# Performance work log

Measured on AMD Instinct MI355X. Metric: run time of the kernel, lower is better.

Reference implementation:

```python
"""One inference step of a 2-layer hybrid streaming encoder trunk (Hymba-style parallel head groups).

Each layer: x += W_out[ retention_group(n) || shortconv_group(n) ] with n = RMSNorm(x), where both
head groups read slices of ONE combined input projection of n; then x += SqReLU-MLP(RMSNorm(x)).
A final RMSNorm is applied. Retention is multi-scale per-head exponential decay (RetNet), computed in
its chunkwise-recurrent form (chunks of CHUNK frames, scan over chunks) with rotary q/k and a
per-head group norm + swish output gate. The short-conv group computes B * conv3(C * h) with a causal
depthwise width-3 convolution.

Inputs:
  x_prompt   (BATCH, SEQ, D_MODEL)            first SEQ frames of BATCH new streams, positions 0..SEQ-1
  x_sample   (DEC_BATCH, DEC_SEQ, D_MODEL)     next frames of running streams, positions PAST_LEN..PAST_LEN+DEC_SEQ-1
  state_ret  (DEPTH, DEC_BATCH, N_RET_HEADS, RET_HEAD_DIM, RET_HEAD_DIM)  retention state after PAST_LEN frames
  state_conv (DEPTH, DEC_BATCH, CONV_K-1, CONV_WIDTH)   last 2 conv-input rows (C*h) of the past
  weights (stacked over DEPTH where per-layer).
Returns tuple:
  (y_prompt         (BATCH, SEQ, D_MODEL),
   y_sample         (DEC_BATCH, DEC_SEQ, D_MODEL),
   new_ret_prompt   (DEPTH, BATCH, N_RET_HEADS, RET_HEAD_DIM, RET_HEAD_DIM),
   new_conv_prompt  (DEPTH, BATCH, CONV_K-1, CONV_WIDTH),
   new_ret_sample   (DEPTH, DEC_BATCH, N_RET_HEADS, RET_HEAD_DIM, RET_HEAD_DIM),
   new_conv_sample  (DEPTH, DEC_BATCH, CONV_K-1, CONV_WIDTH))
"""
import jax, jax.numpy as jnp
from jax import lax

D_MODEL = 1024
BATCH = 8
SEQ = 4096
DEPTH = 2
DEC_BATCH = 16
DEC_SEQ = 16
PAST_LEN = 2048

CHUNK = 64
MIX_WIDTH = D_MODEL
RET_WIDTH = MIX_WIDTH // 2
CONV_WIDTH = MIX_WIDTH - RET_WIDTH
N_RET_HEADS = 4
RET_HEAD_DIM = RET_WIDTH // N_RET_HEADS
CONV_K = 3
D_FF = 4 * D_MODEL
ROPE_BASE = 10000.0
RMS_EPS = 1e-6
GN_EPS = 1e-5
IN_COLS = 4 * RET_WIDTH + 3 * CONV_WIDTH
SPLITS = [RET_WIDTH, 2 * RET_WIDTH, 3 * RET_WIDTH, 4 * RET_WIDTH,
          4 * RET_WIDTH + CONV_WIDTH, 4 * RET_WIDTH + 2 * CONV_WIDTH]


def rms_norm(x, w):
    xf = x.astype(jnp.float32)
    y = xf * lax.rsqrt(jnp.mean(xf * xf, axis=-1, keepdims=True) + RMS_EPS)
    return (y * w.astype(jnp.float32)).astype(x.dtype)


def retention_log_decay():
    return jnp.log(1.0 - jnp.exp2(-5.0 - jnp.arange(N_RET_HEADS, dtype=jnp.float32)))


def rope(x, pos):
    half = RET_HEAD_DIM // 2
    inv = ROPE_BASE ** (-jnp.arange(half, dtype=jnp.float32) / half)
    ang = pos.astype(jnp.float32)[:, None] * inv[None, :]
    cos = jnp.cos(ang)[None, :, None, :]
    sin = jnp.sin(ang)[None, :, None, :]
    x1, x2 = x[..., :half], x[..., half:]
    return jnp.concatenate([x1 * cos - x2 * sin, x1 * sin + x2 * cos], axis=-1)


def retention_chunkwise(q, k, v, r0, chunk):
    """o_n = sum_{m<=n} gamma^(n-m) (q_n . k_m) v_m, via chunkwise recurrence.
    q, k, v (B, L, H, d) float32; r0 (B, H, d, d). Returns o (B, L, H, d), final state."""
    b, l, h, d = q.shape
    nc = l // chunk

    def to_chunks(t):
        return t.reshape(b, nc, chunk, h, d).transpose(1, 0, 3, 2, 4)

    lg = retention_log_decay()
    idx = jnp.arange(chunk, dtype=jnp.float32)
    diff = idx[:, None] - idx[None, :]
    causal = diff >= 0
    dmat = jnp.where(causal[None], jnp.exp(jnp.where(causal, diff, 0.0)[None] * lg[:, None, None]), 0.0)
    q_dec = jnp.exp((idx[None, :] + 1.0) * lg[:, None])
    k_dec = jnp.exp((chunk - 1.0 - idx[None, :]) * lg[:, None])
    chunk_dec = jnp.exp(chunk * lg)

    def step(r, qkv):
        qc, kc, vc = qkv
        s = jnp.einsum('bhnd,bhmd->bhnm', qc, kc) * dmat[None]
        o = (jnp.einsum('bhnm,bhmv->bhnv', s, vc)
             + jnp.einsum('bhnd,bhdv->bhnv', qc * q_dec[None, :, :, None], r))
        r = (r * chunk_dec[None, :, None, None]
             + jnp.einsum('bhmd,bhmv->bhdv', kc * k_dec[None, :, :, None], vc))
        return r, o

    r_final, o = lax.scan(step, r0, (to_chunks(q), to_chunks(k), to_chunks(v)))
    o = o.transpose(1, 0, 3, 2, 4).reshape(b, l, h, d)
    return o, r_final


def hybrid_layer(x, pos, r0, conv_buf, chunk, ln1_w, w_in, conv_w, ret_norm_w, w_out,
                 ln2_w, w_up, w_down):
    b, l, _ = x.shape
    n = rms_norm(x, ln1_w)
    proj = n @ w_in
    q, k, v, g, gate_b, gate_c, hc = jnp.split(proj, SPLITS, axis=-1)

    shp = (b, l, N_RET_HEADS, RET_HEAD_DIM)
    qf = rope(q.reshape(shp).astype(jnp.float32), pos)
    kf = rope(k.reshape(shp).astype(jnp.float32), pos) * (RET_HEAD_DIM ** -0.5)
    vf = v.reshape(shp).astype(jnp.float32)
    o, r_new = retention_chunkwise(qf, kf, vf, r0.astype(jnp.float32), chunk)
    mu = jnp.mean(o, axis=-1, keepdims=True)
    oc = o - mu
    o = oc * lax.rsqrt(jnp.mean(oc * oc, axis=-1, keepdims=True) + GN_EPS)
    o = o.reshape(b, l, RET_WIDTH) * ret_norm_w.astype(jnp.float32)
    ret_out = (jax.nn.silu(g.astype(jnp.float32)) * o).astype(x.dtype)

    u = gate_c * hc
    padded = jnp.concatenate([conv_buf.astype(u.dtype), u], axis=1)
    z = padded[:, 0:l] * conv_w[:, 0]
    for j in range(1, CONV_K):
        z = z + padded[:, j:j + l] * conv_w[:, j]
    conv_out = gate_b * z
    new_buf = padded[:, l:]

    x = x + jnp.concatenate([ret_out, conv_out], axis=-1) @ w_out

    h2 = rms_norm(x, ln2_w)
    x = x + jnp.square(jax.nn.relu(h2 @ w_up)) @ w_down
    return x, r_new, new_buf


def setup_inputs(seed: int = 0) -> dict:
    key = jax.random.key(seed)
    ks = jax.random.split(key, 13)
    f32 = jnp.float32
    nrm = jax.random.normal
    return {
        "x_prompt": nrm(ks[0], (BATCH, SEQ, D_MODEL), f32),
        "x_sample": nrm(ks[1], (DEC_BATCH, DEC_SEQ, D_MODEL), f32),
        "state_ret": 0.1 * nrm(ks[2], (DEPTH, DEC_BATCH, N_RET_HEADS, RET_HEAD_DIM, RET_HEAD_DIM), f32),
        "state_conv": nrm(ks[3], (DEPTH, DEC_BATCH, CONV_K - 1, CONV_WIDTH), f32),
        "ln1_w": 1.0 + 0.02 * nrm(ks[4], (DEPTH, D_MODEL), f32),
        "w_in": nrm(ks[5], (DEPTH, D_MODEL, IN_COLS), f32) * D_MODEL ** -0.5,
        "conv_w": nrm(ks[6], (DEPTH, CONV_WIDTH, CONV_K), f32) * CONV_K ** -0.5,
        "ret_norm_w": 1.0 + 0.02 * nrm(ks[7], (DEPTH, RET_WIDTH), f32),
        "w_out": nrm(ks[8], (DEPTH, MIX_WIDTH, D_MODEL), f32) * MIX_WIDTH ** -0.5,
        "ln2_w": 1.0 + 0.02 * nrm(ks[9], (DEPTH, D_MODEL), f32),
        "w_mlp_up": nrm(ks[10], (DEPTH, D_MODEL, D_FF), f32) * D_MODEL ** -0.5,
        "w_mlp_down": nrm(ks[11], (DEPTH, D_FF, D_MODEL), f32) * D_FF ** -0.5,
        "ln_f_w": 1.0 + 0.02 * nrm(ks[12], (D_MODEL,), f32),
    }


def reference(x_prompt, x_sample, state_ret, state_conv, ln1_w, w_in, conv_w, ret_norm_w,
              w_out, ln2_w, w_mlp_up, w_mlp_down, ln_f_w):
    b_p, l_p, _ = x_prompt.shape
    b_s, l_s, _ = x_sample.shape
    pos_p = jnp.arange(l_p)
    pos_s = PAST_LEN + jnp.arange(l_s)
    chunk_p = min(CHUNK, l_p)
    chunk_s = l_s

    xp, xs = x_prompt, x_sample
    ret_p, conv_p, ret_s, conv_s = [], [], [], []
    for i in range(DEPTH):
        r0_p = jnp.zeros((b_p, N_RET_HEADS, RET_HEAD_DIM, RET_HEAD_DIM), jnp.float32)
        buf0_p = jnp.zeros((b_p, CONV_K - 1, CONV_WIDTH), x_prompt.dtype)
        xp, rp, bp = hybrid_layer(xp, pos_p, r0_p, buf0_p, chunk_p, ln1_w[i], w_in[i], conv_w[i],
                                  ret_norm_w[i], w_out[i], ln2_w[i], w_mlp_up[i], w_mlp_down[i])
        xs, rs, bs = hybrid_layer(xs, pos_s, state_ret[i], state_conv[i], chunk_s, ln1_w[i], w_in[i],
                                  conv_w[i], ret_norm_w[i], w_out[i], ln2_w[i], w_mlp_up[i],
                                  w_mlp_down[i])
        ret_p.append(rp)
        conv_p.append(bp)
        ret_s.append(rs)
        conv_s.append(bs)

    y_prompt = rms_norm(xp, ln_f_w)
    y_sample = rms_norm(xs, ln_f_w)
    new_ret_prompt = jnp.stack(ret_p).astype(state_ret.dtype)
    new_conv_prompt = jnp.stack(conv_p).astype(state_conv.dtype)
    new_ret_sample = jnp.stack(ret_s).astype(state_ret.dtype)
    new_conv_sample = jnp.stack(conv_s).astype(state_conv.dtype)
    return (y_prompt, y_sample, new_ret_prompt, new_conv_prompt, new_ret_sample, new_conv_sample)
```

## Files before the change

### kernel.hip

```cpp
#include <hip/hip_runtime.h>
#include <hip/hip_cooperative_groups.h>
#include <cstdio>
#include <cstdint>
namespace cg = cooperative_groups;
namespace pg8 {
#define PG8_LAS __attribute__((address_space(3)))
typedef unsigned short bf16_t;
typedef short bf16x8 __attribute__((ext_vector_type(8)));
typedef float f32x4 __attribute__((ext_vector_type(4)));
typedef unsigned u32x4 __attribute__((ext_vector_type(4)));
constexpr int BM = 256, BK = 64, HALF = 128, HTB = HALF * BK * 2  , STAGE_BYTES = 8 * HTB, NXCD = 8, WGM = 8;

__host__ __device__ __forceinline__ int lds_byte(int r, int c) { const int st = (r >> 4) * 2 + (c >> 5), rr = r & 15, cc = c & 31, ob = rr * 64 + cc * 2; return st * 1024 + (ob ^ (((ob >> 9) & 1) << 5)); }
__host__ __device__ __forceinline__ void stage_rc(int b, int& R, int& C) { const int st = b / 1024, sb = b % 1024, swz = sb ^ (((sb >> 9) & 1) << 5); R = (st >> 1) * 16 + swz / 64; C = (st & 1) * 32 + (swz % 64) / 2; }
__host__ __device__ __forceinline__ int perm32(int rho) { const int n = rho >> 4, i = rho & 15; return 8 * (i >> 2) + 4 * n + (i & 3); }

struct Unit { int pm, pn, idx; };
struct Gemm { const bf16_t* A; const bf16_t* Bt; int M, N, K, Kloop; };

struct StaticOrder {
    int nM, nN, nwg, G, c;
    __host__ __device__ __forceinline__ void init(int M, int N, int G_, int c_) { nM = M / BM; nN = N / BM; nwg = nM * nN; G = G_; c = c_; }
    __host__ __device__ __forceinline__ void map(int L, int& pm, int& pn) const {
        int wgid = L; { const int q = nwg / NXCD, r = nwg % NXCD, xcd = wgid % NXCD, off = wgid / NXCD; wgid = (xcd < r ? xcd * (q + 1) : r * (q + 1) + (xcd - r) * q) + off; }
// ... 173 lines not shown
    __syncthreads();
}
struct SliceOrder {
    int first, nN, c;
    __device__ __forceinline__ bool next(int i, Unit& u) const { const int idx = c - first; u.pm = MP / BM; u.pn = idx; u.idx = 0; return i == 0 && idx >= 0 && idx < nN; }
    __device__ __forceinline__ void a_ready(const Unit&) const {}
    __device__ __forceinline__ void done(const Unit&) const {}
};
template <class E, int NSL> struct SplitEpi {
    static constexpr bool PERM = E::PERM, AFTER_DRAIN = false;
    E e; float* part; unsigned* cnt; unsigned* tmo; int slice;
    __device__ __forceinline__ void operator()(f32x4 (&acc)[2][2][4][2], const Unit& u, int wr, int wc, int fr, int fq) const {
        constexpr int NG = 8 / NSL;
        const int wid = wr * 4 + wc, lane = fq * 16 + fr;
        f32x4* base = (f32x4*)part + (size_t)(u.pn * 8 + wid) * 32 * 64 + lane;
        const size_t sstride = (size_t)16 * 8 * 32 * 64;
        f32x4* dst = base + (size_t)slice * sstride;
#pragma unroll
        for (int q = 0; q < 32; ++q) asm volatile("global_store_dwordx4 %0, %1, off sc1\n\ts_nop 2" :: "v"(dst + q * 64), "v"(acc[q >> 4][(q >> 3) & 1][(q >> 1) & 3][q & 1]) : "memory");
        asm volatile("s_waitcnt vmcnt(0)" ::: "memory");
        unsigned* cw = cnt + u.pn * 8 + wid;
        if (lane == 0) __hip_atomic_fetch_add(cw, 1u, __ATOMIC_RELAXED, __HIP_MEMORY_SCOPE_AGENT);
        { unsigned sp = 0u;
          while ((unsigned)__builtin_amdgcn_readfirstlane((int)__hip_atomic_load(cw, __ATOMIC_RELAXED, __HIP_MEMORY_SCOPE_AGENT)) < (unsigned)NSL) {
              __builtin_amdgcn_s_sleep(1);
              if (++sp > (1u << 20)) { if (lane == 0) __hip_atomic_store(tmo, 1u, __ATOMIC_RELAXED, __HIP_MEMORY_SCOPE_AGENT); break; }
          } }
        __builtin_amdgcn_fence(__ATOMIC_ACQUIRE, "agent");
#pragma unroll
        for (int s = 0; s < NSL; ++s) {
            if (slice != s) continue;
            f32x4 sum[NG][4];
#pragma unroll
            for (int gi = 0; gi < NG; ++gi)
#pragma unroll
                for (int p = 0; p < 4; ++p) sum[gi][p] = (f32x4){0.f, 0.f, 0.f, 0.f};
#pragma unroll
            for (int sb = 0; sb < NSL; sb += 4) {
                f32x4 t[4][NG][4];
#pragma unroll
                for (int sl = sb; sl < sb + 4; ++sl)
#pragma unroll
                    for (int gi = 0; gi < NG; ++gi)
#pragma unroll
                        for (int p = 0; p < 4; ++p) {
                            const int g = s * NG + gi, ai = g >> 2, m = g & 3, bj = p >> 1, n = p & 1, q = ((ai * 2 + bj) * 4 + m) * 2 + n;
                            if (sl != s) t[sl - sb][gi][p] = base[(size_t)sl * sstride + q * 64];
                        }
#pragma unroll
                for (int sl = sb; sl < sb + 4; ++sl)
#pragma unroll
                    for (int gi = 0; gi < NG; ++gi)
#pragma unroll
                        for (int p = 0; p < 4; ++p) {
                            const int g = s * NG + gi, ai = g >> 2, m = g & 3, bj = p >> 1, n = p & 1;
                            sum[gi][p] += (sl == s) ? acc[ai][bj][m][n] : t[sl - sb][gi][p];
                        }
                asm volatile("" ::: "memory");
            }
#pragma unroll
            for (int gi = 0; gi < NG; ++gi)
#pragma unroll
                for (int p = 0; p < 4; ++p) { const int g = s * NG + gi; acc[g >> 2][p >> 1][g & 3][p & 1] = sum[gi][p]; }
            e(acc, u, wr, wc, fr, fq, ((1u << NG) - 1u) << (s * NG));
        }
    }
};
template <class Epi, class Sched, bool ALIGN_EPI = false, bool SP2 = false>
__device__ __forceinline__ void gemm_phase(PG8_LAS unsigned char* lds, const Gemm g, const Sched& S, const Epi& E) {
    int tid_o = threadIdx.x; asm volatile("" : "+v"(tid_o));
    const int tid = tid_o, wid = __builtin_amdgcn_readfirstlane(tid >> 6), lane = tid & 63, wr = wid >> 2, wc = wid & 3, fr = lane & 15, fq = lane >> 4;
    const int K = g.K, nt = g.Kloop / BK;
    unsigned voffA[2], voffB[2];
#pragma unroll
    for (int i = 0; i < 2; ++i) { int R, C; stage_rc(tid * 16 + i * 8192, R, C); const int Rb = Epi::PERM ? ((R & ~31) + perm32(R & 31)) : R;
        voffA[i] = (unsigned)(R * K + C) * 2u; voffB[i] = (unsigned)(Rb * K + C) * 2u; }
    const size_t kstep = (size_t)(BK * 2);
    const size_t hstep = (size_t)HALF * K * 2;
    const size_t tstep = 2 * hstep;
    const unsigned ldsw = (unsigned)wid * 1024u;
    const int aoff = lds_byte(wr * 64 + fr, fq * 8), boff = lds_byte(wc * 32 + fr, fq * 8);
#define PG8_SA(b, h) (((b) * 2 + (h)) * HTB)
#define PG8_SB(b, h) ((4 + (b) * 2 + (h)) * HTB)
#define PG8_STAGE(bufoff, gbase, voff) do { _Pragma("unroll") for (int _i = 0; _i < 2; ++_i) \
        __builtin_amdgcn_global_load_lds((const unsigned*)((const char*)(gbase) + (voff)[_i]), (PG8_LAS unsigned*)(lds + (bufoff) + ldsw + _i * 8192), 16, 0, 0); } while (0)
#define PG8_LDA(dst, b, h) do { _Pragma("unroll") for (int m = 0; m < 4; ++m) _Pragma("unroll") for (int k = 0; k < 2; ++k) dst[m][k] = *(const PG8_LAS bf16x8*)(lds + PG8_SA(b, h) + aoff + m * 2048 + k * 1024); } while (0)
#define PG8_LDB(dst, b, h) do { _Pragma("unroll") for (int n = 0; n < 2; ++n) _Pragma("unroll") for (int k = 0; k < 2; ++k) dst[n][k] = *(const PG8_LAS bf16x8*)(lds + PG8_SB(b, h) + boff + n * 2048 + k * 1024); } while (0)
#define PG8_MMA(ai, bj, At, Bt) do { __builtin_amdgcn_s_setprio(1); _Pragma("unroll") for (int m = 0; m < 4; ++m) _Pragma("unroll") for (int n = 0; n < 2; ++n) _Pragma("unroll") for (int k = 0; k < 2; ++k) \
        acc[ai][bj][m][n] = __builtin_amdgcn_mfma_f32_16x16x32_bf16(Bt[n][k], At[m][k], acc[ai][bj][m][n], 0, 0, 0); __builtin_amdgcn_s_setprio(0); } while (0)
#define PG8_WAIT_V(n) asm volatile("s_waitcnt vmcnt(" #n ")" ::: "memory")
#define PG8_WAIT_L(n) asm volatile("s_waitcnt lgkmcnt(" #n ")" ::: "memory")
#define PG8_BAR __builtin_amdgcn_s_barrier()
#define PG8_SCHED __builtin_amdgcn_sched_barrier(0)
    Unit cur, nxt; int ui = 0;
    if (!S.next(0, cur)) return;
    f32x4 acc[2][2][4][2];
#pragma unroll
    for (int a = 0; a < 2; ++a)
#pragma unroll
        for (int b = 0; b < 2; ++b)
#pragma unroll
            for (int m = 0; m < 4; ++m)
#pragma unroll
                for (int n = 0; n < 2; ++n) acc[a][b][m][n] = (f32x4){0.f, 0.f, 0.f, 0.f};
    bf16x8 At[4][2], B0[2][2], B1[2][2];
    const char* cA = (const char*)g.A + (size_t)cur.pm * tstep; const char* cB = (const char*)g.Bt + (size_t)cur.pn * tstep;
    S.a_ready(cur);
    if constexpr (SP2) {
        PG8_STAGE(PG8_SB(0, 0), cB, voffB); PG8_STAGE(PG8_SB(0, 1), cB + hstep, voffB); PG8_STAGE(PG8_SA(0, 0), cA, voffA); PG8_STAGE(PG8_SA(0, 1), cA + hstep, voffA);
        if (wr == 1) PG8_BAR;
        PG8_WAIT_V(2); PG8_BAR;
        PG8_STAGE(PG8_SB(1, 0), cB + kstep, voffB); PG8_STAGE(PG8_SA(1, 0), cA + kstep, voffA); PG8_STAGE(PG8_SB(1, 1), cB + hstep + kstep, voffB);
        PG8_WAIT_V(6); PG8_BAR;
    } else {
        PG8_STAGE(PG8_SB(0, 0), cB, voffB); PG8_STAGE(PG8_SA(0, 0), cA, voffA); PG8_STAGE(PG8_SB(0, 1), cB + hstep, voffB); PG8_STAGE(PG8_SA(0, 1), cA + hstep, voffA);
        if (wr == 1) PG8_BAR;
        PG8_WAIT_V(4); PG8_BAR;
        PG8_STAGE(PG8_SB(1, 0), cB + kstep, voffB); PG8_STAGE(PG8_SA(1, 0), cA + kstep, voffA); PG8_STAGE(PG8_SB(1, 1), cB + hstep + kstep, voffB);
        PG8_WAIT_V(6); PG8_BAR;
    }
    for (;;) {
        const bool has_next = S.next(ui + 1, nxt);
        const char* nA = has_next ? (const char*)g.A + (size_t)nxt.pm * tstep : cA; const char* nB = has_next ? (const char*)g.Bt + (size_t)nxt.pn * tstep : cB;
        for (int t = 0; t < nt; t += 2) {
            const bool last = (t == nt - 2);
            const char* a1 = cA + (size_t)(t + 1) * kstep;
            const char* a2 = last ? nA : cA + (size_t)(t + 2) * kstep; const char* b2 = last ? nB : cB + (size_t)(t + 2) * kstep;
            const char* a3 = a2 + kstep; const char* b3 = b2 + kstep;
            if (last && has_next) S.a_ready(nxt);
            if constexpr (SP2) {
            PG8_LDB(B0, 0, 0); PG8_LDB(B1, 0, 1); PG8_SCHED; PG8_LDA(At, 0, 0); PG8_STAGE(PG8_SA(1, 1), a1 + hstep, voffA);
            PG8_WAIT_V(8); PG8_WAIT_L(0); PG8_BAR; PG8_MMA(0, 0, At, B0); PG8_MMA(0, 1, At, B1); PG8_BAR; PG8_SCHED;
            PG8_LDA(At, 0, 1); PG8_STAGE(PG8_SB(0, 0), b2, voffB); PG8_STAGE(PG8_SB(0, 1), b2 + hstep, voffB); PG8_STAGE(PG8_SA(0, 0), a2, voffA);
            PG8_WAIT_V(8); PG8_WAIT_L(0); PG8_BAR; PG8_MMA(1, 0, At, B0); PG8_MMA(1, 1, At, B1); PG8_BAR; PG8_SCHED;
            PG8_LDB(B0, 1, 0); PG8_LDB(B1, 1, 1); PG8_SCHED; PG8_LDA(At, 1, 0); PG8_STAGE(PG8_SA(0, 1), a2 + hstep, voffA);
            PG8_WAIT_V(8); PG8_WAIT_L(0); PG8_BAR; PG8_MMA(0, 0, At, B0); PG8_MMA(0, 1, At, B1); PG8_BAR; PG8_SCHED;
            PG8_LDA(At, 1, 1); PG8_STAGE(PG8_SB(1, 0), b3, voffB); PG8_STAGE(PG8_SB(1, 1), b3 + hstep, voffB); PG8_STAGE(PG8_SA(1, 0), a3, voffA);
            PG8_WAIT_V(8); PG8_WAIT_L(0); PG8_BAR; PG8_MMA(1, 0, At, B0); PG8_MMA(1, 1, At, B1); PG8_BAR; PG8_SCHED;
            } else {
            PG8_LDB(B0, 0, 0); PG8_SCHED; PG8_LDA(At, 0, 0); PG8_STAGE(PG8_SA(1, 1), a1 + hstep, voffA);
            PG8_WAIT_L(8); PG8_BAR; PG8_WAIT_L(0); PG8_MMA(0, 0, At, B0); PG8_BAR; PG8_SCHED;
            PG8_LDB(B1, 0, 1); PG8_STAGE(PG8_SB(0, 0), b2, voffB);
            PG8_BAR; PG8_WAIT_L(0); PG8_MMA(0, 1, At, B1); PG8_BAR;
            PG8_LDA(At, 0, 1); PG8_STAGE(PG8_SA(0, 0), a2, voffA);
            PG8_BAR; PG8_WAIT_L(0); PG8_MMA(1, 0, At, B0); PG8_BAR; PG8_SCHED;
            PG8_STAGE(PG8_SB(0, 1), b2 + hstep, voffB);
            PG8_WAIT_V(6); PG8_BAR; PG8_MMA(1, 1, At, B1); PG8_BAR;
            PG8_LDB(B0, 1, 0); PG8_SCHED; PG8_LDA(At, 1, 0); PG8_STAGE(PG8_SA(0, 1), a2 + hstep, voffA);
            PG8_WAIT_L(8); PG8_BAR; PG8_WAIT_L(0); PG8_MMA(0, 0, At, B0); PG8_BAR; PG8_SCHED;
            PG8_LDB(B1, 1, 1); PG8_STAGE(PG8_SB(1, 0), b3, voffB);
            PG8_BAR; PG8_WAIT_L(0); PG8_MMA(0, 1, At, B1); PG8_BAR;
            PG8_LDA(At, 1, 1); PG8_STAGE(PG8_SA(1, 0), a3, voffA);
            PG8_BAR; PG8_WAIT_L(0); PG8_MMA(1, 0, At, B0); PG8_BAR; PG8_SCHED;
            PG8_STAGE(PG8_SB(1, 1), b3 + hstep, voffB);
            PG8_WAIT_V(6); PG8_BAR; PG8_MMA(1, 1, At, B1); PG8_BAR;
            }
        }
        if constexpr (ALIGN_EPI) { if (wr == 0) PG8_BAR; }
        if constexpr (!Epi::AFTER_DRAIN) { E(acc, cur, wr, wc, fr, fq); S.done(cur); }
        if (!has_next) break;
#pragma unroll
        for (int a = 0; a < 2; ++a)
#pragma unroll
            for (int b = 0; b < 2; ++b)
#pragma unroll
                for (int m = 0; m < 4; ++m)
#pragma unroll
                    for (int n = 0; n < 2; ++n) acc[a][b][m][n] = (f32x4){0.f, 0.f, 0.f, 0.f};
        cur = nxt; cA = nA; cB = nB; ++ui;
        if constexpr (ALIGN_EPI) { if (wr == 1) PG8_BAR; }
    }
    PG8_WAIT_V(0);
    if constexpr (!ALIGN_EPI) { if (wr == 0) PG8_BAR; }
    PG8_BAR;
    if constexpr (Epi::AFTER_DRAIN) { E.fused(acc, cur, wr, wc, fr, fq, lds, wid, lane); S.done(cur); }
#undef PG8_SA
#undef PG8_SB
#undef PG8_STAGE
#undef PG8_LDA
#undef PG8_LDB
#undef PG8_MMA
#undef PG8_WAIT_V
#undef PG8_WAIT_L
#undef PG8_BAR
#undef PG8_SCHED
}
}
#define LAS __attribute__((address_space(3)))
#define XB_TMO      128
#define XB_XCNT(j)  (256  + 64 * (j))
#define XB_XSUB(j)  (1280 + 64 * (j))
#define XB_XGEN(j)  (2304 + 64 * (j))
#define XB_TOP      3328
#define XB_TOPGEN   3392
#define XCD_BAR_WORDS 3456
#define XB_SPIN_CAP (1u << 18)

__device__ __forceinline__ unsigned xb_ld(unsigned* p)              { return __hip_atomic_load(p, __ATOMIC_RELAXED, __HIP_MEMORY_SCOPE_AGENT); }
__device__ __forceinline__ unsigned xb_add(unsigned* p, unsigned v) { return __hip_atomic_fetch_add(p, v, __ATOMIC_RELAXED, __HIP_MEMORY_SCOPE_AGENT); }
__device__ __forceinline__ unsigned xb_xcc_id() { return (unsigned)__builtin_amdgcn_s_getreg((3 << 11) | 20) & 0xFu; }
#define XB_SPIN(cond, bar) do { unsigned _sp = 0; while (cond) { __builtin_amdgcn_s_sleep(1); \
    if ((++_sp & 255u) == 0u) { if (xb_ld(&(bar)[XB_TMO])) break; if (_sp > XB_SPIN_CAP) { atomicAdd(&(bar)[XB_TMO], 1u); break; } } } } while (0)

struct XcdBarrier {
    unsigned* bar; unsigned x;
    volatile LAS unsigned* st;
};

__device__ __forceinline__ XcdBarrier xcd_barrier_post(unsigned* bar, volatile LAS unsigned* st) {
    XcdBarrier b; b.bar = bar; b.x = xb_xcc_id(); b.st = st;
    if (threadIdx.x == 0) (void)xb_add(&bar[XB_XCNT(b.x)], 1u);
    return b;
}
__device__ __forceinline__ void xcd_barrier_complete(unsigned* bar, unsigned x, unsigned& nloc, unsigned& nx) {
    const unsigned G = gridDim.x * gridDim.y * gridDim.z;
    unsigned sum, cnt, mine, sp = 0u;
    for (;;) {
        sum = 0u; cnt = 0u; mine = 0u;
#pragma unroll
        for (unsigned j = 0; j < 16; ++j) { const unsigned c = xb_ld(&bar[XB_XCNT(j)]); sum += c; cnt += (c > 0u) ? 1u : 0u; mine = (j == x) ? c : mine; }
        if (sum == G) break;
        __builtin_amdgcn_s_sleep(1);
        if ((++sp & 255u) == 0u) { if (xb_ld(&bar[XB_TMO])) break; if (sp > XB_SPIN_CAP) { atomicAdd(&bar[XB_TMO], 1u); break; } }
    }
    nloc = mine > 0u ? mine : 1u; nx = cnt > 0u ? cnt : 1u;
}

__device__ __forceinline__ void xcd_barrier(const XcdBarrier& b) {
    asm volatile("s_waitcnt vmcnt(0)" ::: "memory");
    __syncthreads();
    if (threadIdx.x == 0) {
        unsigned* bar = b.bar;
        __builtin_amdgcn_s_waitcnt(0);
        unsigned nloc = b.st[0], nx = b.st[1];
        if (nloc == 0u) { xcd_barrier_complete(bar, b.x, nloc, nx); b.st[0] = nloc; b.st[1] = nx; }
        const unsigned old = xb_add(&bar[XB_XSUB(b.x)], 1u);
        const unsigned gen = old / nloc;
        if (old + 1u == (gen + 1u) * nloc) {
            __builtin_amdgcn_fence(__ATOMIC_RELEASE, "agent");
            asm volatile("s_waitcnt vmcnt(0)" ::: "memory");
            const unsigned og = xb_add(&bar[XB_TOP], 1u);
            const unsigned tg = og / nx;
            if (og + 1u == (tg + 1u) * nx) xb_add(&bar[XB_TOPGEN], 1u);
            else XB_SPIN(xb_ld(&bar[XB_TOPGEN]) == tg, bar);
            __builtin_amdgcn_fence(__ATOMIC_ACQUIRE, "agent");
            xb_add(&bar[XB_XGEN(b.x)], 1u);
            asm volatile("s_waitcnt vmcnt(0)" ::: "memory");
        } else {
            XB_SPIN(xb_ld(&bar[XB_XGEN(b.x)]) == gen, bar);
            __builtin_amdgcn_fence(__ATOMIC_ACQUIRE, "agent");
            asm volatile("s_waitcnt vmcnt(0)" ::: "memory");
        }
    }
    __syncthreads();
}

using pg8::bf16_t; using pg8::bf16x8; using pg8::f32x4; using pg8::u32x4;
using pg8::DM; using pg8::MP; using pg8::MS; using pg8::MT; using pg8::NIN; using pg8::DFF; using pg8::LDP; using pg8::SEQ; using pg8::DSEQ;
using pg8::NBATCH; using pg8::DBATCH; using pg8::DEPTH;
#define LAS __attribute__((address_space(3)))
typedef unsigned u32x2 __attribute__((ext_vector_type(2)));
typedef float f32x2 __attribute__((ext_vector_type(2)));

constexpr int NTHR = 512;
constexpr int LDS_BYTES = 147456;
constexpr size_t O_YP = 0, O_YS = (size_t)MP * DM, O_RETP = O_YS + (size_t)MS * DM, O_CONVP = O_RETP + (size_t)DEPTH * NBATCH * 4 * 16384,
                 O_RETS = O_CONVP + (size_t)DEPTH * NBATCH * 2 * 512, O_CONVS = O_RETS + (size_t)DEPTH * DBATCH * 4 * 16384;
constexpr size_t MiB = 1u << 20;
constexpr size_t WS_WIN = 0, WS_WOUT = 14 * MiB, WS_WUP = 18 * MiB, WS_WDN = 34 * MiB;
constexpr size_t WS_COS = 50 * MiB, WS_SIN = 51 * MiB, WS_SSP = 52 * MiB, WS_SSEG = 55 * MiB;
constexpr size_t WS_CTL = 54 * MiB + 512 * 1024;
constexpr int CTL_WORDS = 8192, CW_CNT = 4096;
constexpr size_t WS_PART = 400 * MiB;
constexpr size_t WS_XB = 71 * MiB;
constexpr size_t WS_PROJ = 136 * MiB;
constexpr size_t WS_MIX = WS_PROJ + (size_t)MT * LDP * 2;
constexpr size_t WS_H = WS_PROJ;
constexpr size_t WS_END = WS_MIX + (size_t)MT * DM * 2;
static_assert(WS_END <= WS_PART && WS_PART + 64 * MiB <= 512 * MiB && WS_XB + (size_t)MT * DM * 2 <= WS_PROJ && WS_END <= 512 * MiB && WS_H + (size_t)MT * DFF * 2 <= WS_END, "ws map");

__device__ __forceinline__ float bf2f(unsigned b) { return __uint_as_float(b << 16); }
__device__ __forceinline__ unsigned pk2(float lo, float hi) { return pg8::cvt_pk_bf16(lo, hi); }
__device__ __forceinline__ float ex2(float x) { return __builtin_amdgcn_exp2f(x); }
__device__ __forceinline__ f32x4 mma(const bf16x8 x, const bf16x8 y, const f32x4 c) { return __builtin_amdgcn_mfma_f32_16x16x32_bf16(x, y, c, 0, 0, 0); }
__device__ __forceinline__ bf16x8 frag(LAS unsigned char* base, int row, int stride, int kg, int kb) { return *(const LAS bf16x8*)(base + row * stride + 16 * kg + 64 * kb); }

constexpr int R_Q = 0, R_K = 17408, R_KT = 34816, R_VT = 53248, R_SP = 71680, R_RT = 80896, R_ST = 115712;
constexpr int SQ = 272, ST = 144;
#define LDS_BAR() do { asm volatile("s_waitcnt lgkmcnt(0)" ::: "memory"); __builtin_amdgcn_s_barrier(); asm volatile("" ::: "memory"); } while (0)
__device__ __forceinline__ void ret_item(LAS unsigned char* lds, const bf16_t* proj, bf16_t* mix, int row0, int nchunks, int CL, int h, float lg2, bool full,
                                         int rinit, const float* rsrc, int nprefix, float* rdst, const float* gnw) {
    int tid_o = threadIdx.x; asm volatile("" : "+v"(tid_o));
    const int tid = tid_o, w = __builtin_amdgcn_readfirstlane(tid >> 6), lane = tid & 63, j = lane & 15, ig = lane >> 4;
    f32x4 R[8];
#pragma unroll
    for (int dt = 0; dt < 8; ++dt) R[dt] = (f32x4){0.f, 0.f, 0.f, 0.f};
    if (rinit == 2) {
#pragma unroll
        for (int dt = 0; dt < 8; ++dt)
#pragma unroll
            for (int t = 0; t < 4; ++t) R[dt][t] = rsrc[(16 * dt + 4 * ig + t) * 128 + 16 * w + j];
    } else if (rinit == 1) {
#pragma unroll 1
        for (int s = 0; s < nprefix; ++s) {
            const float sc = ex2(lg2 * 512.f * (float)(nprefix - 1 - s));
            const float* rp = rsrc + (size_t)s * 16384 + 16 * w + j;
#pragma unroll
            for (int dt = 0; dt < 8; ++dt)
#pragma unroll
                for (int t = 0; t < 4; ++t) R[dt][t] += rp[(16 * dt + 4 * ig + t) * 128] * sc;
        }
    }
    if (full) {
#pragma unroll
        for (int dt = 0; dt < 8; ++dt) { u32x2 p; p.x = pk2(R[dt][0], R[dt][1]); p.y = pk2(R[dt][2], R[dt][3]); *(LAS u32x2*)(lds + R_RT + (16 * w + j) * SQ + (16 * dt + 4 * ig) * 2) = p; }
    }
    const float cdec = ex2(lg2 * (float)CL);
    const float kdec = ex2(lg2 * (float)(CL - 1 - lane));
    u32x4 qreg[2], kreg[2], vreg[2];
    const u32x4 zero4 = (u32x4){0u, 0u, 0u, 0u};
#define RET_LOAD(c) do { _Pragma("unroll") for (int it = 0; it < 2; ++it) { \
        const int qm = (tid + NTHR * it) >> 4, qd = (tid + NTHR * it) & 15, kd = w + 8 * it; \
        const bf16_t* rb = proj + (size_t)(row0 + (c) * 64) * LDP + h * 128; \
        qreg[it] = (full && qm < CL) ? *(const u32x4*)(rb + (size_t)qm * LDP + 8 * qd) : zero4; \
        kreg[it] = (lane < CL) ? *(const u32x4*)(rb + (size_t)lane * LDP + 512 + 8 * kd) : zero4; \
        vreg[it] = (lane < CL) ? *(const u32x4*)(rb + (size_t)lane * LDP + 1024 + 8 * kd) : zero4; } } while (0)
    RET_LOAD(0);
    for (int c = 0; c < nchunks; ++c) {
#pragma unroll
        for (int it = 0; it < 2; ++it) {
            const int qm = (tid + NTHR * it) >> 4, qd = (tid + NTHR * it) & 15, kd = w + 8 * it;
            if (full) { *(LAS u32x4*)(lds + R_Q + qm * SQ + 16 * qd) = qreg[it]; *(LAS u32x4*)(lds + R_K + lane * SQ + 16 * kd) = kreg[it]; }
#pragma unroll
            for (int e = 0; e < 4; ++e) {
                const unsigned kw = kreg[it][e], vw = vreg[it][e];
                const unsigned kp = pk2(bf2f(kw & 0xffffu) * kdec, bf2f(kw >> 16) * kdec);
                *(LAS unsigned short*)(lds + R_KT + (8 * kd + 2 * e) * ST + 2 * lane) = (unsigned short)(kp & 0xffffu);
                *(LAS unsigned short*)(lds + R_KT + (8 * kd + 2 * e + 1) * ST + 2 * lane) = (unsigned short)(kp >> 16);
                *(LAS unsigned short*)(lds + R_VT + (8 * kd + 2 * e) * ST + 2 * lane) = (unsigned short)(vw & 0xffffu);
                *(LAS unsigned short*)(lds + R_VT + (8 * kd + 2 * e + 1) * ST + 2 * lane) = (unsigned short)(vw >> 16);
            }
        }
        if (c + 1 < nchunks) RET_LOAD(c + 1);
        u32x2 sgr[4];
        if (full) {
#pragma unroll
            for (int nt = 0; nt < 4; ++nt) {
                const int n = 16 * nt + j;
                sgr[nt] = n < CL ? *(const u32x2*)(proj + (size_t)(row0 + c * 64 + n) * LDP + 1536 + h * 128 + 16 * w + 4 * ig) : (u32x2){0u, 0u};
            }
        }
        LDS_BAR();
        f32x4 o[4];
        if (full) {
            const int mt = w & 3;
#pragma unroll
            for (int q2 = 0; q2 < 2; ++q2) {
                const int nt = 2 * (w >> 2) + q2;
                f32x4 s = (f32x4){0.f, 0.f, 0.f, 0.f};
#pragma unroll
                for (int kb = 0; kb < 4; ++kb) s = mma(frag(lds + R_K, 16 * mt + j, SQ, ig, kb), frag(lds + R_Q, 16 * nt + j, SQ, ig, kb), s);
                const int n = 16 * nt + j, m0 = 16 * mt + 4 * ig;
#pragma unroll
                for (int t = 0; t < 4; ++t) { const int df = n - (m0 + t); s[t] = df >= 0 ? s[t] * ex2(lg2 * (float)df) : 0.f; }
                u32x2 p; p.x = pk2(s[0], s[1]); p.y = pk2(s[2], s[3]);
                *(LAS u32x2*)(lds + R_SP + n * ST + m0 * 2) = p;
            }
            LDS_BAR();
            bf16x8 rt[4], vt[2], qf[4][4], sf[4][2];
#pragma unroll
            for (int kb = 0; kb < 4; ++kb) rt[kb] = frag(lds + R_RT, 16 * w + j, SQ, ig, kb);
#pragma unroll
            for (int kb = 0; kb < 2; ++kb) vt[kb] = frag(lds + R_VT, 16 * w + j, ST, ig, kb);
#pragma unroll
            for (int nt = 0; nt < 4; ++nt) {
#pragma unroll
                for (int kb = 0; kb < 4; ++kb) qf[nt][kb] = frag(lds + R_Q, 16 * nt + j, SQ, ig, kb);
#pragma unroll
                for (int kb = 0; kb < 2; ++kb) sf[nt][kb] = frag(lds + R_SP, 16 * nt + j, ST, ig, kb);
            }
            f32x4 a[4], b[4];
#pragma unroll
            for (int nt = 0; nt < 4; ++nt) { a[nt] = (f32x4){0.f, 0.f, 0.f, 0.f}; b[nt] = (f32x4){0.f, 0.f, 0.f, 0.f}; }
#pragma unroll
            for (int kb = 0; kb < 4; ++kb)
#pragma unroll
                for (int nt = 0; nt < 4; ++nt) a[nt] = mma(rt[kb], qf[nt][kb], a[nt]);
#pragma unroll
            for (int kb = 0; kb < 2; ++kb)
#pragma unroll
                for (int nt = 0; nt < 4; ++nt) b[nt] = mma(vt[kb], sf[nt][kb], b[nt]);
#pragma unroll
            for (int nt = 0; nt < 4; ++nt) {
                const float qd = ex2(lg2 * (float)(16 * nt + j + 1));
                o[nt] = b[nt] + a[nt] * qd;
                float s1 = (o[nt][0] + o[nt][1]) + (o[nt][2] + o[nt][3]);
                float s2 = (o[nt][0] * o[nt][0] + o[nt][1] * o[nt][1]) + (o[nt][2] * o[nt][2] + o[nt][3] * o[nt][3]);
                s1 += __shfl_xor(s1, 16); s1 += __shfl_xor(s1, 32); s2 += __shfl_xor(s2, 16); s2 += __shfl_xor(s2, 32);
                if (ig == 0) *(LAS f32x2*)(lds + R_ST + ((16 * nt + j) * 8 + w) * 8) = (f32x2){s1, s2};
            }
        }
        {
            bf16x8 vt[2], kt[8][2];
#pragma unroll
            for (int kb = 0; kb < 2; ++kb) vt[kb] = frag(lds + R_VT, 16 * w + j, ST, ig, kb);
#pragma unroll
            for (int dt = 0; dt < 8; ++dt)
#pragma unroll
                for (int kb = 0; kb < 2; ++kb) kt[dt][kb] = frag(lds + R_KT, 16 * dt + j, ST, ig, kb);
#pragma unroll
            for (int dt = 0; dt < 8; ++dt) R[dt] = R[dt] * cdec;
#pragma unroll
            for (int kb = 0; kb < 2; ++kb)
#pragma unroll
                for (int dt = 0; dt < 8; ++dt) R[dt] = mma(kt[dt][kb], vt[kb], R[dt]);
        }
        if (full && c + 1 < nchunks) {
#pragma unroll
            for (int dt = 0; dt < 8; ++dt) { u32x2 p; p.x = pk2(R[dt][0], R[dt][1]); p.y = pk2(R[dt][2], R[dt][3]); *(LAS u32x2*)(lds + R_RT + (16 * w + j) * SQ + (16 * dt + 4 * ig) * 2) = p; }
        }
        LDS_BAR();
        if (full) {
            const f32x4 gw = *(const f32x4*)(gnw + h * 128 + 16 * w + 4 * ig);
#pragma unroll
            for (int nt = 0; nt < 4; ++nt) {
                const int n = 16 * nt + j;
                if (n < CL) {
                    const LAS f32x4* sp = (const LAS f32x4*)(lds + R_ST + n * 64);
                    const f32x4 p0 = sp[0], p1 = sp[1], p2 = sp[2], p3 = sp[3];
                    const float s1 = (p0[0] + p0[2]) + (p1[0] + p1[2]) + (p2[0] + p2[2]) + (p3[0] + p3[2]);
                    const float s2 = (p0[1] + p0[3]) + (p1[1] + p1[3]) + (p2[1] + p2[3]) + (p3[1] + p3[3]);
                    const float mean = s1 * (1.0f / 128.0f);
                    const float var = fmaxf(s2 * (1.0f / 128.0f) - mean * mean, 0.f);
                    const float rstd = __builtin_amdgcn_rsqf(var + pg8::GN_EPS);
                    const size_t row = (size_t)(row0 + c * 64 + n);
                    const u32x2 sg = sgr[nt];
                    const float g0 = bf2f(sg.x & 0xffffu), g1 = bf2f(sg.x >> 16), g2 = bf2f(sg.y & 0xffffu), g3 = bf2f(sg.y >> 16);
                    u32x2 p;
                    p.x = pk2((o[nt][0] - mean) * rstd * gw[0] * g0, (o[nt][1] - mean) * rstd * gw[1] * g1);
                    p.y = pk2((o[nt][2] - mean) * rstd * gw[2] * g2, (o[nt][3] - mean) * rstd * gw[3] * g3);
                    *(u32x2*)(mix + row * DM + h * 128 + 16 * w + 4 * ig) = p;
                }
            }
        }
    }
#undef RET_LOAD
    if (rdst) {
#pragma unroll
        for (int dt = 0; dt < 8; ++dt)
#pragma unroll
            for (int t = 0; t < 4; ++t) rdst[(16 * dt + 4 * ig + t) * 128 + 16 * w + j] = R[dt][t];
    }
    LDS_BAR();
}
__device__ __forceinline__ float head_lg2(int h) { return h == 0 ? -0.04580368961312479f : h == 1 ? -0.02272007650008353f : h == 2 ? -0.011315313227834146f : -0.005646563141142063f; }

__device__ __forceinline__ void conv_phase(const bf16_t* proj, bf16_t* mix, const float* conv_w  , const float* sconv  , int bx_, int nthr) {
    int tid_o = threadIdx.x; asm volatile("" : "+v"(tid_o));
    const int gtid = bx_ * NTHR + tid_o;
    const int nitems = (MT / 16) * 64;
    for (int it = gtid; it < nitems; it += nthr) {
        const int co = it & 63, rb = it >> 6, r0 = rb * 16, c0 = co * 8;
        float w0[8], w1[8], w2[8], um2[8], um1[8];
#pragma unroll
        for (int e = 0; e < 8; ++e) { w0[e] = conv_w[(c0 + e) * 3 + 0]; w1[e] = conv_w[(c0 + e) * 3 + 1]; w2[e] = conv_w[(c0 + e) * 3 + 2]; }
        const bool seq_start = r0 < MP ? ((r0 & (SEQ - 1)) == 0) : true;
        if (seq_start) {
            if (r0 < MP) {
#pragma unroll
                for (int e = 0; e < 8; ++e) { um2[e] = 0.f; um1[e] = 0.f; }
            } else {
                const float* sb = sconv + (size_t)((r0 - MP) >> 4) * 1024 + c0;
#pragma unroll
                for (int e = 0; e < 8; ++e) { um2[e] = sb[e]; um1[e] = sb[512 + e]; }
            }
        } else {
            const u32x4 a = *(const u32x4*)(proj + (size_t)(r0 - 2) * LDP + 2560 + c0), b = *(const u32x4*)(proj + (size_t)(r0 - 1) * LDP + 2560 + c0);
#pragma unroll
            for (int e = 0; e < 4; ++e) { um2[2 * e] = bf2f(a[e] & 0xffffu); um2[2 * e + 1] = bf2f(a[e] >> 16); um1[2 * e] = bf2f(b[e] & 0xffffu); um1[2 * e + 1] = bf2f(b[e] >> 16); }
        }
#pragma unroll 4
        for (int i = 0; i < 16; ++i) {
            const size_t row = (size_t)(r0 + i);
            const u32x4 uu = *(const u32x4*)(proj + row * LDP + 2560 + c0), bb = *(const u32x4*)(proj + row * LDP + 2048 + c0);
            float res[8];
#pragma unroll
            for (int e = 0; e < 4; ++e) {
                const float u0 = bf2f(uu[e] & 0xffffu), u1 = bf2f(uu[e] >> 16), b0 = bf2f(bb[e] & 0xffffu), b1 = bf2f(bb[e] >> 16);
                res[2 * e] = b0 * (w0[2 * e] * um2[2 * e] + w1[2 * e] * um1[2 * e] + w2[2 * e] * u0);
                res[2 * e + 1] = b1 * (w0[2 * e + 1] * um2[2 * e + 1] + w1[2 * e + 1] * um1[2 * e + 1] + w2[2 * e + 1] * u1);
                um2[2 * e] = um1[2 * e]; um1[2 * e] = u0; um2[2 * e + 1] = um1[2 * e + 1]; um1[2 * e + 1] = u1;
            }
            u32x4 o; o.x = pk2(res[0], res[1]); o.y = pk2(res[2], res[3]); o.z = pk2(res[4], res[5]); o.w = pk2(res[6], res[7]);
            *(u32x4*)(mix + row * DM + 512 + c0) = o;
        }
    }
}

__device__ __forceinline__ void conv_weight(const float* W, int K, int N, bf16_t* Wt, const float* ksc, int mode, int gtid, int nthr, int p0 = 0, int p1 = 1, int np = 1) {
    const int nall = (K / 8) * N, it0 = (int)((long)nall * p0 / np), nitems = (int)((long)nall * p1 / np);
    for (int it = it0 + gtid; it < nitems; it += nthr) {
        const int ko = it / N, np = it - ko * N, k0 = ko * 8;
        int col = np; float cs = 1.f;
        if (mode == 1) {
            const int pn = np >> 8, bj = (np >> 7) & 1, t = np & 127;
            if (pn < 4) { col = (pn < 2 ? 0 : 512) + 128 * (2 * (pn & 1) + (t >> 6)) + 64 * bj + (t & 63); if (pn >= 2) cs = 0.08838834764831845f; }
            else if (pn >= 10) col = (bj ? 3072 : 2560) + 128 * (pn - 10) + t;
        }
        float v[8];
#pragma unroll
        for (int e = 0; e < 8; ++e) v[e] = W[(size_t)(k0 + e) * N + col] * (ksc ? ksc[k0 + e] : 1.f) * cs;
        u32x4 o; o.x = pk2(v[0], v[1]); o.y = pk2(v[2], v[3]); o.z = pk2(v[4], v[5]); o.w = pk2(v[6], v[7]);
        *(u32x4*)(Wt + (size_t)np * K + k0) = o;
    }
}
__device__ __forceinline__ float wave_sum(float v) {
#pragma unroll
    for (int o = 1; o < 64; o <<= 1) v += __shfl_xor(v, o);
    return v;
}

#define BG_IDS(P) int bg_t_ = threadIdx.x; asm volatile("" : "+v"(bg_t_)); const int bg_gtid = (bx - (P)) * NTHR + bg_t_, bg_n = (G - (P)) * NTHR
struct Args { const float* in[13]; float* out; unsigned char* ws; };

__global__ void __launch_bounds__(NTHR, 2) hymba_fwd(Args args) {
    extern __shared__ __attribute__((aligned(16))) unsigned char lds_raw[];
    LAS unsigned char* lds = (LAS unsigned char*)lds_raw;
    cg::grid_group grid = cg::this_grid();
    const int tid = threadIdx.x, lane = tid & 63, wave = __builtin_amdgcn_readfirstlane(tid >> 6);
    const int G = gridDim.x, bx = blockIdx.x;
    const int gtid = bx * NTHR + tid, nthr = G * NTHR, gw = bx * 8 + wave, ngw = G * 8;
    unsigned char* ws = args.ws;
    const float* x_prompt = args.in[0]; const float* x_sample = args.in[1]; const float* state_ret = args.in[2]; const float* state_conv = args.in[3];
    const float* ln1_w = args.in[4]; const float* w_in = args.in[5]; const float* conv_w = args.in[6]; const float* ret_norm_w = args.in[7];
    const float* w_out = args.in[8]; const float* ln2_w = args.in[9]; const float* w_up = args.in[10]; const float* w_dn = args.in[11]; const float* ln_f_w = args.in[12];
    float* out = args.out;
    bf16_t* WtIn = (bf16_t*)(ws + WS_WIN); bf16_t* WtOut = (bf16_t*)(ws + WS_WOUT); bf16_t* WtUp = (bf16_t*)(ws + WS_WUP); bf16_t* WtDn = (bf16_t*)(ws + WS_WDN);
    float* ssp = (float*)(ws + WS_SSP); float* sseg = (float*)(ws + WS_SSEG);
    bf16_t* xb = (bf16_t*)(ws + WS_XB); bf16_t* proj = (bf16_t*)(ws + WS_PROJ); bf16_t* mix = (bf16_t*)(ws + WS_MIX); bf16_t* Hb = (bf16_t*)(ws + WS_H);
    unsigned* ctl = (unsigned*)(ws + WS_CTL); float* part = (float*)(ws + WS_PART);
    volatile LAS unsigned* MISC = (volatile LAS unsigned*)(lds + 131072 + 512);
    if (tid < 64) MISC[tid] = 0u;
    if (bx == 0) { for (int i = tid; i < CTL_WORDS; i += NTHR) ctl[i] = 0u; }
    __syncthreads();
    int kslice = 256; asm volatile("" : "+s"(kslice));
    LAS float* rbuf = (LAS float*)(lds + 131072 + 1024);
    float* X = out;

    conv_weight(w_in, DM, NIN, WtIn, ln1_w, 1, gtid, nthr);
    for (int r = gw; r < MT; r += ngw) {
        const float* xr = r < MP ? x_prompt + (size_t)r * DM : x_sample + (size_t)(r - MP) * DM;
        float s = 0.f;
#pragma unroll
        for (int q = 0; q < 4; ++q) {
            const f32x4 v = *(const f32x4*)(xr + 256 * q + 4 * lane);
            u32x2 p; p.x = pk2(v[0], v[1]); p.y = pk2(v[2], v[3]);
            *(u32x2*)(xb + (size_t)r * DM + 256 * q + 4 * lane) = p;
            s += (v[0] * v[0] + v[1] * v[1]) + (v[2] * v[2] + v[3] * v[3]);
        }
        s = wave_sum(s);
        if (lane < 16) ssp[(size_t)r * 16 + lane] = lane == 0 ? s : 0.f;
    }
    grid.sync();
    XcdBarrier bar = xcd_barrier_post(ctl, MISC + 8);

#pragma unroll 1
    for (int l = 0; l < DEPTH; ++l) {
        {
            const bf16_t* Bw = WtIn + (size_t)l * NIN * DM;
            pg8::EpiIn E{proj, rbuf, out + O_CONVP + (size_t)l * NBATCH * 1024, out + O_CONVS + (size_t)l * DBATCH * 1024};
            { pg8::Gemm g{xb, Bw, MP, NIN, DM, DM}; pg8::StaticOrder S; S.init(MP, NIN, G, bx); pg8::rstd_prepass(rbuf, ssp, S); pg8::gemm_phase<pg8::EpiIn, pg8::StaticOrder, true, true>(lds, g, S, E); }
#pragma unroll 1
            for (int s = 0; s < DM / 256; ++s) {
                pg8::Gemm g{xb + s * 256, Bw + s * 256, MT, NIN, DM, kslice}; pg8::SliceOrder S{s * (NIN / 256), NIN / 256, bx}; pg8::rstd_prepass(rbuf, ssp, S);
                pg8::SplitEpi<pg8::EpiIn, 4> E2{E, part, ctl + CW_CNT + (l * 4 + 0) * 128, ctl + 16, s};
                pg8::gemm_phase<pg8::SplitEpi<pg8::EpiIn, 4>, pg8::SliceOrder, false, true>(lds, g, S, E2);
            }
            if (bx >= 56 && G > 56) { BG_IDS(56);
                conv_weight(w_out + (size_t)l * DM * DM, DM, DM, WtOut + (size_t)l * DM * DM, nullptr, 0, bg_gtid, bg_n);
                conv_weight(w_up + (size_t)l * DM * DFF, DM, DFF, WtUp + (size_t)l * DFF * DM, ln2_w + l * DM, 0, bg_gtid, bg_n, 0, 1, 2); }
        }
        xcd_barrier(bar);
        for (int k2 = 0; ; ++k2) {
            int it;
            if (G == 256) { if (k2 == 0) it = bx; else if (k2 == 1 && bx >= 224) it = bx + 32; else break; }
            else { it = bx + k2 * G; if (it >= 288) break; }
            if (it < 224) {
                const int b = it / 28, rem = it - b * 28, h = rem / 7, sg = rem - h * 7;
                ret_item(lds, proj, mix, b * SEQ + sg * 512, 8, 64, h, head_lg2(h), false, 0, nullptr, 0, sseg + (size_t)((b * 4 + h) * 8 + sg) * 16384, nullptr);
            } else {
                const int si = it - 224, b = si >> 2, h = si & 3;
                ret_item(lds, proj, mix, MP + b * DSEQ, 1, DSEQ, h, head_lg2(h), true, 2, state_ret + (size_t)((l * DBATCH + b) * 4 + h) * 16384, 0,
                         out + O_RETS + (size_t)((l * DBATCH + b) * 4 + h) * 16384, ret_norm_w + l * 512);
            }
        }
        conv_phase(proj, mix, conv_w + (size_t)l * 512 * 3, state_conv + (size_t)l * DBATCH * 1024, bx, nthr);
        xcd_barrier(bar);
        for (int it = bx; it < 256; it += G) {
            const int b = it >> 5, h = (it >> 3) & 3, sg = it & 7;
            ret_item(lds, proj, mix, b * SEQ + sg * 512, 8, 64, h, head_lg2(h), true, sg > 0 ? 1 : 0, sseg + (size_t)((b * 4 + h) * 8) * 16384, sg,
                     sg == 7 ? out + O_RETP + (size_t)((l * NBATCH + b) * 4 + h) * 16384 : nullptr, ret_norm_w + l * 512);
        }
        xcd_barrier(bar);
        {
            const bf16_t* Bw = WtOut + (size_t)l * DM * DM;
            pg8::EpiRes E{l == 0 ? x_prompt : X, l == 0 ? x_sample : X + (size_t)MP * DM, X, xb, ssp};
            { pg8::Gemm g{mix, Bw, MP, DM, DM, DM}; pg8::StaticOrder S; S.init(MP, DM, G, bx); pg8::gemm_phase<pg8::EpiRes, pg8::StaticOrder, true, true>(lds, g, S, E); }
#pragma unroll 1
            for (int s = 0; s < DM / 256; ++s) {
                pg8::Gemm g{mix + s * 256, Bw + s * 256, MT, DM, DM, kslice}; pg8::SliceOrder S{s * (DM / 256), DM / 256, bx};
                pg8::SplitEpi<pg8::EpiRes, 4> E2{E, part, ctl + CW_CNT + (l * 4 + 1) * 128, ctl + 16, s};
                pg8::gemm_phase<pg8::SplitEpi<pg8::EpiRes, 4>, pg8::SliceOrder, false, true>(lds, g, S, E2);
            }
            if (bx >= 16 && G > 16) { BG_IDS(16);
                conv_weight(w_up + (size_t)l * DM * DFF, DM, DFF, WtUp + (size_t)l * DFF * DM, ln2_w + l * DM, 0, bg_gtid, bg_n, 1, 2, 2);
                conv_weight(w_dn + (size_t)l * DFF * DM, DFF, DM, WtDn + (size_t)l * DM * DFF, nullptr, 0, bg_gtid, bg_n, 0, 1, 4); }
        }
        xcd_barrier(bar);
        {
            const bf16_t* Bw = WtUp + (size_t)l * DFF * DM;
            pg8::EpiUp E{Hb, rbuf};
            { pg8::Gemm g{xb, Bw, MP, DFF, DM, DM}; pg8::StaticOrder S; S.init(MP, DFF, G, bx); pg8::rstd_prepass(rbuf, ssp, S); pg8::gemm_phase<pg8::EpiUp, pg8::StaticOrder, true, true>(lds, g, S, E); }
#pragma unroll 1
            for (int s = 0; s < DM / 256; ++s) {
                pg8::Gemm g{xb + s * 256, Bw + s * 256, MT, DFF, DM, kslice}; pg8::SliceOrder S{s * (DFF / 256), DFF / 256, bx}; pg8::rstd_prepass(rbuf, ssp, S);
                pg8::SplitEpi<pg8::EpiUp, 4> E2{E, part, ctl + CW_CNT + (l * 4 + 2) * 128, ctl + 16, s};
                pg8::gemm_phase<pg8::SplitEpi<pg8::EpiUp, 4>, pg8::SliceOrder, false, true>(lds, g, S, E2);
            }
            if (bx >= 64 && G > 64) { BG_IDS(64); conv_weight(w_dn + (size_t)l * DFF * DM, DFF, DM, WtDn + (size_t)l * DM * DFF, nullptr, 0, bg_gtid, bg_n, 1, 4, 4); }
        }
        xcd_barrier(bar);
        {
            const bf16_t* Bw = WtDn + (size_t)l * DM * DFF;
            pg8::EpiRes E{X, X + (size_t)MP * DM, X, xb, ssp};
            { pg8::Gemm g{Hb, Bw, MP, DM, DFF, DFF}; pg8::StaticOrder S; S.init(MP, DM, G, bx); pg8::gemm_phase<pg8::EpiRes, pg8::StaticOrder, true, true>(lds, g, S, E); }
#pragma unroll 1
            for (int s = 0; s < 8; ++s) {
                pg8::Gemm g{Hb + s * 512, Bw + s * 512, MT, DM, DFF, 2 * kslice}; pg8::SliceOrder S{s * (DM / 256), DM / 256, bx};
                pg8::SplitEpi<pg8::EpiRes, 8> E2{E, part, ctl + CW_CNT + (l * 4 + 3) * 128, ctl + 16, s};
                pg8::gemm_phase<pg8::SplitEpi<pg8::EpiRes, 8>, pg8::SliceOrder, false, true>(lds, g, S, E2);
            }
            if (l == 0 && bx >= 32 && G > 32) { BG_IDS(32); conv_weight(w_in + (size_t)DM * NIN, DM, NIN, WtIn + (size_t)NIN * DM, ln1_w + DM, 1, bg_gtid, bg_n); }
        }
        xcd_barrier(bar);
    }
    int tid2 = threadIdx.x; asm volatile("" : "+v"(tid2));
    const int lane2 = tid2 & 63, gw2 = bx * 8 + __builtin_amdgcn_readfirstlane(tid2 >> 6);
    for (int r = gw2; r < MT; r += ngw) {
        const float rs = pg8::row_rstd(ssp, r);
        float* xr = X + (size_t)r * DM;
#pragma unroll
        for (int q = 0; q < 4; ++q) {
            const f32x4 v = *(const f32x4*)(xr + 256 * q + 4 * lane2), wv = *(const f32x4*)(ln_f_w + 256 * q + 4 * lane2);
            *(f32x4*)(xr + 256 * q + 4 * lane2) = v * rs * wv;
        }
    }
}

extern "C" void kernel_launch(void* const* d_in, const int* in_sizes, int n_in, void* d_out, int out_size, void* d_ws, size_t ws_size, hipStream_t stream) {
    static int grid = 0;
    if (grid == 0) {
        int dev = 0, cus = 0, per_cu = 0;
        if (n_in != 13 || ws_size < WS_END) { fprintf(stderr, "kernel_launch: unexpected n_in %d / ws_size %zu (need %zu)\n", n_in, ws_size, (size_t)WS_END); grid = -1; return; }
        hipGetDevice(&dev);
        hipDeviceGetAttribute(&cus, hipDeviceAttributeMultiprocessorCount, dev);
        hipFuncSetAttribute((const void*)hymba_fwd, hipFuncAttributeMaxDynamicSharedMemorySize, LDS_BYTES);
        hipOccupancyMaxActiveBlocksPerMultiprocessor(&per_cu, (const void*)hymba_fwd, NTHR, LDS_BYTES);
        if (per_cu < 1) { fprintf(stderr, "kernel_launch: occupancy query says %d blocks/CU\n", per_cu); per_cu = 1; }
        (void)hipGetLastError();
        grid = cus;
    }
    if (grid < 0) return;
    Args a{};
    for (int i = 0; i < 13; ++i) a.in[i] = (const float*)d_in[i];
    a.out = (float*)d_out; a.ws = (unsigned char*)d_ws;
    void* kargs[] = {&a};
    hipError_t e = hipLaunchCooperativeKernel((const void*)hymba_fwd, dim3(grid), dim3(NTHR), kargs, LDS_BYTES, stream);
    if (e != hipSuccess) fprintf(stderr, "cooperative launch failed: %s (grid %d)\n", hipGetErrorString(e), grid);
}
```

Baseline: 2.344 ms.

## Add dedicated segment-state kernel with 128-row chunks and batch prefix-state loads

Replaces the generic ret_item call used for per-segment retention state accumulation with a specialized seg_item. It processes 128-frame chunks (4 per 512-frame segment) instead of 64-frame chunks and skips the unused q/output path, so fewer iterations, barriers and LDS round-trips are needed. The prefix-state combination loop now loads four segment states at once before accumulating, which exposes more memory-level parallelism. In exchange register pressure rises from the larger tv buffer and the extra bf16 staging, and the bf16 rounding of decayed k values changes slightly with the longer chunk.

```diff
diff --git a/kernel.hip b/kernel.hip
--- a/kernel.hip
+++ b/kernel.hip
@@ -499,13 +499,23 @@
             for (int t = 0; t < 4; ++t) R[dt][t] = rsrc[(16 * dt + 4 * ig + t) * 128 + 16 * w + j];
     } else if (rinit == 1) {
 #pragma unroll 1
-        for (int s = 0; s < nprefix; ++s) {
-            const float sc = ex2(lg2 * 512.f * (float)(nprefix - 1 - s));
-            const float* rp = rsrc + (size_t)s * 16384 + 16 * w + j;
-#pragma unroll
-            for (int dt = 0; dt < 8; ++dt)
-#pragma unroll
-                for (int t = 0; t < 4; ++t) R[dt][t] += rp[(16 * dt + 4 * ig + t) * 128] * sc;
+        for (int s0 = 0; s0 < nprefix; s0 += 4) {
+            f32x4 tv[4][8];
+#pragma unroll
+            for (int k = 0; k < 4; ++k) {
+                const int s = s0 + k < nprefix ? s0 + k : nprefix - 1;
+                const float* rp = rsrc + (size_t)s * 16384 + 16 * w + j;
+#pragma unroll
+                for (int dt = 0; dt < 8; ++dt)
+#pragma unroll
+                    for (int t = 0; t < 4; ++t) tv[k][dt][t] = rp[(16 * dt + 4 * ig + t) * 128];
+            }
+#pragma unroll
+            for (int k = 0; k < 4; ++k) {
+                const float sc = s0 + k < nprefix ? ex2(lg2 * 512.f * (float)(nprefix - 1 - s0 - k)) : 0.f;
+#pragma unroll
+                for (int dt = 0; dt < 8; ++dt) R[dt] += tv[k][dt] * sc;
+            }
         }
     }
     if (full) {
@@ -649,6 +659,52 @@
             for (int t = 0; t < 4; ++t) rdst[(16 * dt + 4 * ig + t) * 128 + 16 * w + j] = R[dt][t];
     }
     LDS_BAR();
+}
+__device__ __forceinline__ void seg_item(LAS unsigned char* lds, const bf16_t* proj, int row0, int h, float lg2, float* rdst) {
+    int tid_o = threadIdx.x; asm volatile("" : "+v"(tid_o));
+    const int tid = tid_o, w = __builtin_amdgcn_readfirstlane(tid >> 6), lane = tid & 63, j = lane & 15, ig = lane >> 4;
+    const int m = tid & 127, d0 = tid >> 7;
+    constexpr int S_KT = 0, S_VT = 128 * SQ;
+    f32x4 R[8];
+#pragma unroll
+    for (int dt = 0; dt < 8; ++dt) R[dt] = (f32x4){0.f, 0.f, 0.f, 0.f};
+    const float cdec = ex2(lg2 * 128.f), kdec = ex2(lg2 * (float)(127 - m));
+    u32x4 kreg[4], vreg[4];
+#define SEG_LOAD(c) do { const bf16_t* rb = proj + (size_t)(row0 + (c) * 128 + m) * LDP + h * 128; _Pragma("unroll") for (int it = 0; it < 4; ++it) { \
+        kreg[it] = *(const u32x4*)(rb + 512 + 8 * (d0 + 4 * it)); vreg[it] = *(const u32x4*)(rb + 1024 + 8 * (d0 + 4 * it)); } } while (0)
+    SEG_LOAD(0);
+    for (int c = 0; c < 4; ++c) {
+#pragma unroll
+        for (int it = 0; it < 4; ++it) {
+            const int kd = d0 + 4 * it;
+#pragma unroll
+            for (int e = 0; e < 4; ++e) {
+                const unsigned kw = kreg[it][e], vw = vreg[it][e];
+                const unsigned kp = pk2(bf2f(kw & 0xffffu) * kdec, bf2f(kw >> 16) * kdec);
+                *(LAS unsigned short*)(lds + S_KT + (8 * kd + 2 * e) * SQ + 2 * m) = (unsigned short)(kp & 0xffffu);
+                *(LAS unsigned short*)(lds + S_KT + (8 * kd + 2 * e + 1) * SQ + 2 * m) = (unsigned short)(kp >> 16);
+                *(LAS unsigned short*)(lds + S_VT + (8 * kd + 2 * e) * SQ + 2 * m) = (unsigned short)(vw & 0xffffu);
+                *(LAS unsigned short*)(lds + S_VT + (8 * kd + 2 * e + 1) * SQ + 2 * m) = (unsigned short)(vw >> 16);
+            }
+        }
+        if (c + 1 < 4) SEG_LOAD(c + 1);
+        LDS_BAR();
+        bf16x8 vt[4];
+#pragma unroll
+        for (int kb = 0; kb < 4; ++kb) vt[kb] = frag(lds + S_VT, 16 * w + j, SQ, ig, kb);
+#pragma unroll
+        for (int dt = 0; dt < 8; ++dt) {
+            R[dt] = R[dt] * cdec;
+#pragma unroll
+            for (int kb = 0; kb < 4; ++kb) R[dt] = mma(frag(lds + S_KT, 16 * dt + j, SQ, ig, kb), vt[kb], R[dt]);
+        }
+        LDS_BAR();
+    }
+#undef SEG_LOAD
+#pragma unroll
+    for (int dt = 0; dt < 8; ++dt)
+#pragma unroll
+        for (int t = 0; t < 4; ++t) rdst[(16 * dt + 4 * ig + t) * 128 + 16 * w + j] = R[dt][t];
 }
 __device__ __forceinline__ float head_lg2(int h) { return h == 0 ? -0.04580368961312479f : h == 1 ? -0.02272007650008353f : h == 2 ? -0.011315313227834146f : -0.005646563141142063f; }
 
@@ -784,7 +840,7 @@
             else { it = bx + k2 * G; if (it >= 288) break; }
             if (it < 224) {
                 const int b = it / 28, rem = it - b * 28, h = rem / 7, sg = rem - h * 7;
-                ret_item(lds, proj, mix, b * SEQ + sg * 512, 8, 64, h, head_lg2(h), false, 0, nullptr, 0, sseg + (size_t)((b * 4 + h) * 8 + sg) * 16384, nullptr);
+                seg_item(lds, proj, b * SEQ + sg * 512, h, head_lg2(h), sseg + (size_t)((b * 4 + h) * 8 + sg) * 16384);
             } else {
                 const int si = it - 224, b = si >> 2, h = si & 3;
                 ret_item(lds, proj, mix, MP + b * DSEQ, 1, DSEQ, h, head_lg2(h), true, 2, state_ret + (size_t)((l * DBATCH + b) * 4 + h) * 16384, 0,
```

After: 2.287 ms. 1.02x faster.
